# Performance work log

Hardware: AMD Instinct MI355X
Metric: run time of the kernel (lower is better)

Reference implementation:

```python
"""One layer of a hybrid decoder trunk: parallel sliding-window GQA with sinks and HGRN2 branches merged by per-channel sigmoid gates, sandwich RMSNorm, SwiGLU FFN and per-layer input embeddings.

Inputs:  x (BATCH, SEQ, D_MODEL) f32, p (DEPTH, BATCH, SEQ, 256) f32, positions (BATCH, SEQ) int32, plus per-layer parameters stacked on a leading DEPTH axis.
Output:  (BATCH, SEQ, D_MODEL)
"""
import jax, jax.numpy as jnp
from jax import lax
import numpy as np

D_MODEL = 2048
BATCH = 2
SEQ = 8192
DEPTH = 1

PLE_DIM = 256

ATTN_HEADS = 16
ATTN_KV_HEADS = 4
ATTN_HEAD_DIM = 64
ATTN_GROUP = ATTN_HEADS // ATTN_KV_HEADS
ATTN_Q_WIDTH = ATTN_HEADS * ATTN_HEAD_DIM
ATTN_KV_WIDTH = ATTN_KV_HEADS * ATTN_HEAD_DIM
WINDOW = 128
ATTN_BLOCK = 128
ROPE_THETA = 10000.0

HGRN_WIDTH = D_MODEL // 2
HGRN_EXPAND = 128
HGRN_HEADS = HGRN_WIDTH // HGRN_EXPAND
HGRN_DK = HGRN_EXPAND
HGRN_DV = HGRN_WIDTH // HGRN_HEADS
HGRN_CHUNK = 64

D_FF = ((8 * D_MODEL + 3 * 256 - 1) // (3 * 256)) * 256

RMS_EPS = 1e-6

IN_SIZES = (ATTN_Q_WIDTH, ATTN_KV_WIDTH, ATTN_KV_WIDTH,
            HGRN_HEADS * HGRN_DK, HGRN_HEADS * HGRN_DK, HGRN_HEADS * HGRN_DV, HGRN_HEADS * HGRN_DV,
            D_MODEL, D_MODEL)
IN_WIDTH = sum(IN_SIZES)


def rms_norm(x, gain):
    xf = x.astype(jnp.float32)
    y = xf * lax.rsqrt(jnp.mean(xf * xf, axis=-1, keepdims=True) + RMS_EPS)
    return (y * gain.astype(jnp.float32)).astype(x.dtype)


def rotary(t, positions):
    half = t.shape[-1] // 2
    inv_freq = ROPE_THETA ** (-jnp.arange(half, dtype=jnp.float32) / half)
    ang = positions.astype(jnp.float32)[..., None] * inv_freq
    cos = jnp.cos(ang)[:, :, None, :]
    sin = jnp.sin(ang)[:, :, None, :]
    t1 = t[..., :half].astype(jnp.float32)
    t2 = t[..., half:].astype(jnp.float32)
    return jnp.concatenate([t1 * cos - t2 * sin, t2 * cos + t1 * sin], axis=-1).astype(t.dtype)


def sliding_window_attention(q, k, v, sinks):
    B, S, _, D = q.shape
    nb = S // ATTN_BLOCK
    qb = q.reshape(B, nb, ATTN_BLOCK, ATTN_KV_HEADS, ATTN_GROUP, D)

    def band(t):
        tp = jnp.pad(t, ((0, 0), (ATTN_BLOCK, 0), (0, 0), (0, 0)))
        tb = tp.reshape(B, nb + 1, ATTN_BLOCK, ATTN_KV_HEADS, D)
        return jnp.concatenate([tb[:, :-1], tb[:, 1:]], axis=2)

    kb, vb = band(k), band(v)
    scores = jnp.einsum('bnqhgd,bnkhd->bnhgqk', qb, kb,
                        preferred_element_type=jnp.float32) * (D ** -0.5)
    qi = jnp.arange(ATTN_BLOCK)[:, None] + ATTN_BLOCK
    ki = jnp.arange(2 * ATTN_BLOCK)[None, :]
    local = (ki <= qi) & (qi - ki < WINDOW)
    not_pad = (jnp.arange(nb) > 0)[:, None, None] | (ki >= ATTN_BLOCK)[None]
    valid = local[None] & not_pad
    scores = jnp.where(valid[None, :, None, None], scores, -jnp.inf)
    sink = jnp.broadcast_to(
        sinks.astype(jnp.float32).reshape(1, 1, ATTN_KV_HEADS, ATTN_GROUP, 1, 1),
        scores.shape[:-1] + (1,))
    probs = jax.nn.softmax(jnp.concatenate([scores, sink], axis=-1), axis=-1)[..., :-1]
    out = jnp.einsum('bnhgqk,bnkhd->bnqhgd', probs.astype(v.dtype), vb)
    return out.reshape(B, S, ATTN_HEADS * D)


def hgrn2_recurrence(q, f_logit, i, lb):
    B, S = q.shape[0], q.shape[1]
    nc = S // HGRN_CHUNK
    lb = lb.astype(jnp.float32)
    z = f_logit.astype(jnp.float32)
    log_f = jnp.log(lb + (1.0 - lb) * jax.nn.sigmoid(z))
    k = (1.0 - lb) * jax.nn.sigmoid(-z)
    qf = jax.nn.silu(q.astype(jnp.float32)) * (HGRN_DK ** -0.5)
    vf = i.astype(jnp.float32)

    def to_chunks(t):
        return t.reshape(B, nc, HGRN_CHUNK, HGRN_HEADS, t.shape[-1]).transpose(1, 0, 3, 2, 4)

    qc, kc, vc = to_chunks(qf), to_chunks(k), to_chunks(vf)
    bc = jnp.cumsum(to_chunks(log_f), axis=3)
    causal = jnp.tril(jnp.ones((HGRN_CHUNK, HGRN_CHUNK), dtype=bool))

    def step(state, inp):
        q_c, k_c, v_c, b_c = inp
        b_last = b_c[:, :, -1:, :]
        o_inter = jnp.einsum('bhtk,bhkv->bhtv', q_c * jnp.exp(b_c), state)
        diff = b_c[:, :, :, None, :] - b_c[:, :, None, :, :]
        decay = jnp.exp(jnp.where(causal[:, :, None], diff, -jnp.inf))
        scores = jnp.einsum('bhtk,bhsk,bhtsk->bhts', q_c, k_c, decay)
        o_intra = jnp.einsum('bhts,bhsv->bhtv', scores, v_c)
        new_state = (jnp.exp(b_last[:, :, 0, :])[..., None] * state
                     + jnp.einsum('bhsk,bhsv->bhkv', k_c * jnp.exp(b_last - b_c), v_c))
        return new_state, o_inter + o_intra

    state0 = jnp.zeros((B, HGRN_HEADS, HGRN_DK, HGRN_DV), jnp.float32)
    _, o = lax.scan(step, state0, (qc, kc, vc, bc))
    return o.transpose(1, 0, 3, 2, 4).reshape(B, S, HGRN_HEADS, HGRN_DV).astype(q.dtype)


def setup_inputs(seed: int = 0) -> dict:
    key = jax.random.key(seed)
    ks = jax.random.split(key, 20)

    def dense(k, fan_in, fan_out):
        return jax.random.normal(k, (DEPTH, fan_in, fan_out), jnp.float32) * fan_in ** -0.5

    def gain(k, n):
        return 1.0 + 0.02 * jax.random.normal(k, (DEPTH, n), jnp.float32)

    return {
        "x": jax.random.normal(ks[0], (BATCH, SEQ, D_MODEL), jnp.float32),
        "p": jax.random.normal(ks[1], (DEPTH, BATCH, SEQ, PLE_DIM), jnp.float32),
        "positions": jnp.broadcast_to(jnp.arange(SEQ, dtype=jnp.int32), (BATCH, SEQ)),
        "g_mix_pre": gain(ks[2], D_MODEL),
        "w_in": dense(ks[3], D_MODEL, IN_WIDTH),
        "attn_sinks": jax.random.normal(ks[4], (DEPTH, ATTN_HEADS), jnp.float32),
        "hgrn_lb_logits": 0.5 * jax.random.normal(ks[5], (DEPTH + 1, HGRN_HEADS * HGRN_DK), jnp.float32),
        "hgrn_gnorm": gain(ks[6], HGRN_DV),
        "w_attn_branch": dense(ks[7], ATTN_Q_WIDTH, D_MODEL),
        "w_hgrn_branch": dense(ks[8], HGRN_HEADS * HGRN_DV, D_MODEL),
        "w_out": dense(ks[9], D_MODEL, D_MODEL),
        "g_mix_post": gain(ks[10], D_MODEL),
        "g_ffn_pre": gain(ks[11], D_MODEL),
        "w_gate_up": dense(ks[12], D_MODEL, 2 * D_FF),
        "w_down": dense(ks[13], D_FF, D_MODEL),
        "g_ffn_post": gain(ks[14], D_MODEL),
        "g_ple_pre": gain(ks[15], D_MODEL),
        "w_ple_gate": dense(ks[16], D_MODEL, D_MODEL),
        "w_ple_proj": dense(ks[17], PLE_DIM, D_MODEL),
        "g_ple_post": gain(ks[18], D_MODEL),
    }


def reference(x, p, positions, g_mix_pre, w_in, attn_sinks, hgrn_lb_logits, hgrn_gnorm,
              w_attn_branch, w_hgrn_branch, w_out, g_mix_post, g_ffn_pre, w_gate_up, w_down,
              g_ffn_post, g_ple_pre, w_ple_gate, w_ple_proj, g_ple_post):
    B, S, _ = x.shape
    split_at = np.cumsum(IN_SIZES)[:-1].tolist()
    lb_all = jnp.cumsum(jax.nn.softmax(hgrn_lb_logits.astype(jnp.float32), axis=0), axis=0)
    for layer in range(DEPTH):
        h = rms_norm(x, g_mix_pre[layer])
        proj = h @ w_in[layer]
        aq, ak, av, hq, hf, hi, hg, gate_a, gate_b = jnp.split(proj, split_at, axis=-1)

        aq = rotary(aq.reshape(B, S, ATTN_HEADS, ATTN_HEAD_DIM), positions)
        ak = rotary(ak.reshape(B, S, ATTN_KV_HEADS, ATTN_HEAD_DIM), positions)
        av = av.reshape(B, S, ATTN_KV_HEADS, ATTN_HEAD_DIM)
        y_attn = sliding_window_attention(aq, ak, av, attn_sinks[layer])

        o = hgrn2_recurrence(hq.reshape(B, S, HGRN_HEADS, HGRN_DK),
                             hf.reshape(B, S, HGRN_HEADS, HGRN_DK),
                             hi.reshape(B, S, HGRN_HEADS, HGRN_DV),
                             lb_all[layer].reshape(HGRN_HEADS, HGRN_DK))
        o = rms_norm(o, hgrn_gnorm[layer]) * jax.nn.silu(hg.reshape(B, S, HGRN_HEADS, HGRN_DV))
        y_hgrn = o.reshape(B, S, HGRN_HEADS * HGRN_DV)

        merged = (jax.nn.sigmoid(gate_a) * (y_attn @ w_attn_branch[layer])
                  + jax.nn.sigmoid(gate_b) * (y_hgrn @ w_hgrn_branch[layer]))
        x = x + rms_norm(merged @ w_out[layer], g_mix_post[layer])

        h = rms_norm(x, g_ffn_pre[layer])
        gate, up = jnp.split(h @ w_gate_up[layer], 2, axis=-1)
        x = x + rms_norm((jax.nn.silu(gate) * up) @ w_down[layer], g_ffn_post[layer])

        ple_gate = jax.nn.sigmoid(rms_norm(x, g_ple_pre[layer]) @ w_ple_gate[layer])
        e = (p[layer].astype(x.dtype) @ w_ple_proj[layer]) * ple_gate
        x = x + rms_norm(e, g_ple_post[layer])
    return x
```

## Files before the change

### kernel.hip

```cpp
#include <hip/hip_runtime.h>
#include <hip/hip_cooperative_groups.h>
#include <cstdio>
#include <cstdint>
namespace cg = cooperative_groups;

#define LAS __attribute__((address_space(3)))
typedef unsigned short bf16_t;
typedef short bf16x8 __attribute__((ext_vector_type(8)));
typedef short bf16x4 __attribute__((ext_vector_type(4)));
typedef float f32x4 __attribute__((ext_vector_type(4)));
typedef float f32x2 __attribute__((ext_vector_type(2)));
typedef unsigned u32x4 __attribute__((ext_vector_type(4)));
typedef unsigned u32x2 __attribute__((ext_vector_type(2)));

constexpr int T = 16384, SEQ = 8192, DM = 2048, INW = 9728, DFF = 5632, NGU = 11264;
constexpr float RMS_EPS = 1e-6f;
constexpr size_t MiB = 1u << 20;
constexpr size_t WS_LB = 65536;
constexpr size_t WS_WMRG = 1 * MiB, WS_WOUT = 9 * MiB, WS_WGU = 17 * MiB, WS_WDN = 61 * MiB, WS_WPG = 83 * MiB, WS_WPP = 91 * MiB;
constexpr size_t WS_HB = 92 * MiB;
constexpr size_t WS_PB = 156 * MiB;
constexpr size_t WS_ROPE = 164 * MiB;
constexpr size_t WS_DC = 164 * MiB;
constexpr size_t WS_PART = 166 * MiB;
constexpr size_t WS_BIG = 168 * MiB;
constexpr size_t WS_WIN = WS_BIG, WS_Q = 206 * MiB, WS_K = 238 * MiB, WS_VT = 246 * MiB, WS_HQ = 254 * MiB, WS_HZ = 286 * MiB, WS_HVT = 318 * MiB,
                 WS_HG = 350 * MiB, WS_GSA = 382 * MiB, WS_GSB = 446 * MiB, WS_END = 510 * MiB;
constexpr size_t WS_ST = WS_BIG;
constexpr size_t WS_MRG = WS_HQ;
constexpr size_t WS_ACT = 334 * MiB;
constexpr size_t WS_Y1 = WS_BIG;
constexpr size_t WS_Y2 = WS_BIG;
constexpr size_t WS_E0 = 334 * MiB;
constexpr size_t WS_E = WS_BIG;
constexpr size_t WS_X2 = 398 * MiB;
constexpr int LDS_BYTES = 159744;
constexpr int LDS_CTL = LDS_BYTES - 1024;

typedef float f32x2_t_ __attribute__((ext_vector_type(2)));
typedef __bf16 bf16x2_t_ __attribute__((ext_vector_type(2)));
__device__ __forceinline__ unsigned cvtpk_(float lo, float hi) { const f32x2_t_ v = {lo, hi}; const bf16x2_t_ b = __builtin_convertvector(v, bf16x2_t_); return __builtin_bit_cast(unsigned, b); }
__device__ __forceinline__ unsigned f2bf(float f) { return cvtpk_(f, f) & 0xffffu; }
__device__ __forceinline__ float bf2f(unsigned h) { return __builtin_bit_cast(float, h << 16); }
__device__ __forceinline__ unsigned pk2(float lo, float hi) { return cvtpk_(lo, hi); }
__device__ __forceinline__ unsigned f2bf_sw(float f) { unsigned u = __builtin_bit_cast(unsigned, f); return (u + 0x7fffu + ((u >> 16) & 1u)) >> 16; }
__device__ __forceinline__ unsigned pk2_sw(float lo, float hi) { return f2bf_sw(lo) | (f2bf_sw(hi) << 16); }
__device__ __forceinline__ float bflo(unsigned w) { return __builtin_bit_cast(float, w << 16); }
__device__ __forceinline__ float bfhi(unsigned w) { return __builtin_bit_cast(float, w & 0xffff0000u); }
__device__ __forceinline__ float wave_sum(float v) {
#pragma unroll
    for (int o = 1; o < 64; o <<= 1) v += __shfl_xor(v, o);
    return v;
}
__device__ __forceinline__ float sigmoidf_(float x) { return __builtin_amdgcn_rcpf(1.0f + __expf(-x)); }
__device__ __forceinline__ f32x4 mfma16(bf16x8 a, bf16x8 b, f32x4 c) { return __builtin_amdgcn_mfma_f32_16x16x32_bf16(a, b, c, 0, 0, 0); }

namespace pg8 {
constexpr int BM = 256, BK = 64, HALF = 128, HTB = HALF * BK * 2, NXCD = 8, WGM = 8;
__host__ __device__ __forceinline__ int lds_byte(int r, int c) { const int st = (r >> 4) * 2 + (c >> 5), rr = r & 15, cc = c & 31, ob = rr * 64 + cc * 2; return st * 1024 + (ob ^ (((ob >> 9) & 1) << 5)); }
__host__ __device__ __forceinline__ void stage_rc(int b, int& R, int& C) { const int st = b / 1024, sb = b % 1024, swz = sb ^ (((sb >> 9) & 1) << 5); R = (st >> 1) * 16 + swz / 64; C = (st & 1) * 32 + (swz % 64) / 2; }
__host__ __device__ __forceinline__ int perm32(int rho) { const int n = rho >> 4, i = rho & 15; return 8 * (i >> 2) + 4 * n + (i & 3); }

struct Unit { int pm, pn, koff, half; };
struct Gemm { const bf16_t* A; const bf16_t* Bt; int ld; int nt; };

struct StaticOrder {
    int nM, nN, nwg, G, c;
    __device__ void init(int M, int N, int G_, int c_) { nM = M / BM; nN = N / BM; nwg = nM * nN; G = G_; c = c_; }
    __device__ bool next(int i, Unit& u) const {
        const long L = (long)i * G + c; if (L >= nwg) return false;
        int wgid = (int)L; { const int q = nwg / NXCD, r = nwg % NXCD, xcd = wgid % NXCD, off = wgid / NXCD; wgid = (xcd < r ? xcd * (q + 1) : r * (q + 1) + (xcd - r) * q) + off; }
        const int nig = WGM * nN, gid = wgid / nig, fm = gid * WGM, gsz = (nM - fm) < WGM ? (nM - fm) : WGM;
        u.pm = fm + ((wgid % nig) % gsz); u.pn = (wgid % nig) / gsz; u.koff = 0; u.half = 0; return true;
    }
};
struct SplitKOrder {
    StaticOrder b; int kbytes;
    __device__ bool next(int i, Unit& u) const { if (!b.next(i >> 1, u)) return false; u.half = i & 1; u.koff = (i & 1) * kbytes; return true; }
};

__device__ __forceinline__ unsigned cvt_pk_bf16(float lo, float hi) { unsigned r; asm volatile("v_cvt_pk_bf16_f32 %0, %1, %2" : "=v"(r) : "v"(lo), "v"(hi)); return r; }
__device__ __forceinline__ u32x4 pack8(f32x4 a, f32x4 b) { u32x4 w; w.x = cvt_pk_bf16(a[0], a[1]); w.y = cvt_pk_bf16(a[2], a[3]); w.z = cvt_pk_bf16(b[0], b[1]); w.w = cvt_pk_bf16(b[2], b[3]); return w; }

template <class Epi, class Sched>
__device__ __forceinline__ void gemm_phase(LAS unsigned char* lds, const Gemm g, const Sched& S, const Epi& E, int tid_in) {
    int tid_ = tid_in; asm volatile("" : "+v"(tid_));
    const int tid = tid_, wid = __builtin_amdgcn_readfirstlane(tid >> 6), lane = tid & 63, wr = wid >> 2, wc = wid & 3, fr = lane & 15, fq = lane >> 4;
    const int K = g.ld, nt = g.nt;
    unsigned voffA[2], voffB[2];
#pragma unroll
    for (int i = 0; i < 2; ++i) { int R, C; stage_rc(tid * 16 + i * 8192, R, C); const int Rb = (R & ~31) + perm32(R & 31);
        voffA[i] = (unsigned)(R * K + C) * 2u; voffB[i] = (unsigned)(Rb * K + C) * 2u; }
    const size_t kstep = (size_t)(BK * 2);
    const size_t hstep = (size_t)HALF * K * 2;
    const size_t tstep = 2 * hstep;
    const unsigned ldsw = (unsigned)wid * 1024u;
    const int aoff = lds_byte(wr * 64 + fr, fq * 8), boff = lds_byte(wc * 32 + fr, fq * 8);
#define PG8_SA(b, h) (((b) * 2 + (h)) * HTB)
#define PG8_SB(b, h) ((4 + (b) * 2 + (h)) * HTB)
#define PG8_STAGE(bufoff, gbase, voff) do { _Pragma("unroll") for (int _i = 0; _i < 2; ++_i) \
        __builtin_amdgcn_global_load_lds((const unsigned*)((const char*)(gbase) + (voff)[_i]), (LAS unsigned*)(lds + (bufoff) + ldsw + _i * 8192), 16, 0, 0); } while (0)
#define PG8_LDA(dst, b, h) do { _Pragma("unroll") for (int m = 0; m < 4; ++m) _Pragma("unroll") for (int k = 0; k < 2; ++k) dst[m][k] = *(const LAS bf16x8*)(lds + PG8_SA(b, h) + aoff + m * 2048 + k * 1024); } while (0)
#define PG8_LDB(dst, b, h) do { _Pragma("unroll") for (int n = 0; n < 2; ++n) _Pragma("unroll") for (int k = 0; k < 2; ++k) dst[n][k] = *(const LAS bf16x8*)(lds + PG8_SB(b, h) + boff + n * 2048 + k * 1024); } while (0)
#define PG8_MMA(ai, bj, At, Bt) do { __builtin_amdgcn_s_setprio(1); _Pragma("unroll") for (int m = 0; m < 4; ++m) _Pragma("unroll") for (int n = 0; n < 2; ++n) _Pragma("unroll") for (int k = 0; k < 2; ++k) \
        acc[ai][bj][m][n] = __builtin_amdgcn_mfma_f32_16x16x32_bf16(Bt[n][k], At[m][k], acc[ai][bj][m][n], 0, 0, 0); __builtin_amdgcn_s_setprio(0); } while (0)
#define PG8_WAIT_V(n) asm volatile("s_waitcnt vmcnt(" #n ")" ::: "memory")
#define PG8_WAIT_L(n) asm volatile("s_waitcnt lgkmcnt(" #n ")" ::: "memory")
#define PG8_BAR __builtin_amdgcn_s_barrier()
#define PG8_SCHED __builtin_amdgcn_sched_barrier(0)
    Unit cur, nxt; int ui = 0;
    if (!S.next(0, cur)) return;
    f32x4 acc[2][2][4][2];
#pragma unroll
    for (int a = 0; a < 2; ++a)
// ... 28 lines not shown
            PG8_WAIT_V(6); PG8_WAIT_L(0); PG8_BAR; PG8_MMA(1, 0, At, B0); PG8_MMA(1, 1, At, B1); PG8_BAR; PG8_SCHED;
        }
        if (wr == 0) PG8_BAR;
        const bool keep = E(acc, cur, wr, wc, fr, fq);
        if (!has_next) break;
        if (!keep) {
#pragma unroll
            for (int a = 0; a < 2; ++a)
#pragma unroll
                for (int b = 0; b < 2; ++b)
#pragma unroll
                    for (int m = 0; m < 4; ++m)
#pragma unroll
                        for (int n = 0; n < 2; ++n) acc[a][b][m][n] = (f32x4){0.f, 0.f, 0.f, 0.f};
        }
        cur = nxt; cA = nA; cB = nB; ++ui;
        if (wr == 1) PG8_BAR;
    }
    PG8_WAIT_V(0);
    PG8_BAR;
#undef PG8_SA
#undef PG8_SB
#undef PG8_STAGE
#undef PG8_LDA
#undef PG8_LDB
#undef PG8_MMA
#undef PG8_WAIT_V
#undef PG8_WAIT_L
#undef PG8_BAR
#undef PG8_SCHED
}

struct EpiProj {
    unsigned char* ws; LAS unsigned char* lds;
    __device__ __forceinline__ bool operator()(f32x4 (&acc)[2][2][4][2], const Unit& u, int wr, int wc, int fr, int fq) const {
        const int pn = u.pn; const int row0 = u.pm * BM + wr * 64 + fr;
        if (pn < 5) {
            const float* rope = (const float*)(ws + WS_ROPE);
            const bool isq = pn < 4;
            bf16_t* O = (bf16_t*)(ws + (isq ? WS_Q : WS_K)); const int ldo = isq ? 1024 : 256, hcol = isq ? (pn * 4 + wc) * 64 : wc * 64; const float sc = isq ? 0.125f : 1.0f;
#pragma unroll
            for (int ai = 0; ai < 2; ++ai) {
                f32x4 tb[4][4];
#pragma unroll
                for (int m = 0; m < 4; ++m) { const f32x4* rp = (const f32x4*)(rope + (size_t)(row0 + ai * HALF + m * 16) * 64 + 8 * fq); tb[m][0] = rp[0]; tb[m][1] = rp[1]; tb[m][2] = rp[8]; tb[m][3] = rp[9]; }
#pragma unroll
                for (int m = 0; m < 4; ++m) {
                    const int row = row0 + ai * HALF + m * 16;
                    const f32x4 c0 = tb[m][0], c1 = tb[m][1], s0 = tb[m][2], s1 = tb[m][3];
                    const f32x4 x1a = acc[ai][0][m][0], x1b = acc[ai][0][m][1], x2a = acc[ai][1][m][0], x2b = acc[ai][1][m][1];
                    const f32x4 o1a = (x1a * c0 - x2a * s0) * sc, o1b = (x1b * c1 - x2b * s1) * sc;
                    const f32x4 o2a = (x2a * c0 + x1a * s0) * sc, o2b = (x2b * c1 + x1b * s1) * sc;
                    bf16_t* op = O + (size_t)row * ldo + hcol + 8 * fq;
                    *(u32x4*)op = pack8(o1a, o1b); *(u32x4*)(op + 32) = pack8(o2a, o2b);
                }
            }
        } else if (pn == 5 || (pn >= 14 && pn < 18)) {
            bf16_t* O = (bf16_t*)(ws + ((pn == 5) ? WS_VT : WS_HVT + (size_t)(pn - 14) * 256 * T * 2));
            LAS unsigned char* xl = lds + 131072 + (wr * 4 + wc) * 3456;
            const int lane = fr + 16 * fq;
#pragma unroll
            for (int ai = 0; ai < 2; ++ai)
#pragma unroll
                for (int bj = 0; bj < 2; ++bj)
#pragma unroll
                    for (int p = 0; p < 2; ++p) {
#pragma unroll
                        for (int mm = 0; mm < 2; ++mm)
#pragma unroll
                            for (int n = 0; n < 2; ++n)
#pragma unroll
                                for (int i = 0; i < 4; ++i)
                                    *(LAS bf16_t*)(xl + (8 * fq + 4 * n + i) * 80 + (16 * mm + fr) * 2) = (bf16_t)f2bf(acc[ai][bj][2 * p + mm][n][i]);
                        asm volatile("s_waitcnt lgkmcnt(0)" ::: "memory");
#pragma unroll
                        for (int h2 = 0; h2 < 2; ++h2) {
                            const int cl = (lane >> 2) + 16 * h2, chk = lane & 3;
                            const u32x4 v = *(const LAS u32x4*)(xl + cl * 80 + chk * 16);
                            *(u32x4*)(O + (size_t)(bj * HALF + wc * 32 + cl) * T + u.pm * BM + ai * HALF + wr * 64 + 32 * p + 8 * chk) = v;
                        }
                        asm volatile("s_waitcnt lgkmcnt(0)" ::: "memory");
                    }
        } else {
            size_t ooff; int ldo, cb; int mode;
            if (pn < 10) { ooff = WS_HQ; ldo = 1024; cb = (pn - 6) * 256; mode = 3; }
            else if (pn < 14) { ooff = WS_HZ; ldo = 1024; cb = (pn - 10) * 256; mode = 0; }
            else if (pn < 22) { ooff = WS_HG; ldo = 1024; cb = (pn - 18) * 256; mode = 2; }
            else if (pn < 30) { ooff = WS_GSA; ldo = 2048; cb = (pn - 22) * 256; mode = 1; }
            else { ooff = WS_GSB; ldo = 2048; cb = (pn - 30) * 256; mode = 1; }
            bf16_t* O = (bf16_t*)(ws + ooff);
            const float osc = (mode == 3) ? 0.08838834764831845f : 1.0f;
#pragma unroll
            for (int ai = 0; ai < 2; ++ai)
#pragma unroll
                for (int m = 0; m < 4; ++m) {
                    bf16_t* rowp = O + (size_t)(row0 + ai * HALF + m * 16) * ldo + cb + wc * 32 + 8 * fq;
#pragma unroll
                    for (int bj = 0; bj < 2; ++bj) {
                        f32x4 v[2] = {acc[ai][bj][m][0], acc[ai][bj][m][1]};
#pragma unroll
                        for (int n = 0; n < 2; ++n)
#pragma unroll
                            for (int i = 0; i < 4; ++i) { const float x = v[n][i]; const float s = sigmoidf_(x); v[n][i] = (mode == 0) ? x : (mode == 1) ? s : x * s * osc; }
                        *(u32x4*)(rowp + bj * HALF) = pack8(v[0], v[1]);
                    }
                }
        }
        return false;
    }
};
struct EpiMerged {
    const bf16_t *GSA, *GSB; bf16_t* O;
    __device__ __forceinline__ bool operator()(f32x4 (&acc)[2][2][4][2], const Unit& u, int wr, int wc, int fr, int fq) const {
        const int row0 = u.pm * BM + wr * 64 + fr, col0 = u.pn * BM + wc * 32 + 8 * fq;
#pragma unroll
        for (int ai = 0; ai < 2; ++ai) {
            u32x4 gb[4][2], ga[4][2];
#pragma unroll
            for (int m = 0; m < 4; ++m)
#pragma unroll
                for (int bj = 0; bj < 2; ++bj) {
                    const size_t off = (size_t)(row0 + ai * HALF + m * 16) * DM + col0 + bj * HALF;
                    gb[m][bj] = *(const u32x4*)(GSB + off);
                    if (u.half == 0) ga[m][bj] = *(const u32x4*)(GSA + off);
                }
#pragma unroll
            for (int m = 0; m < 4; ++m)
#pragma unroll
                for (int bj = 0; bj < 2; ++bj) {
                    const size_t off = (size_t)(row0 + ai * HALF + m * 16) * DM + col0 + bj * HALF;
                    const u32x4 sb = gb[m][bj];
                    const float fb[8] = {bflo(sb.x), bfhi(sb.x), bflo(sb.y), bfhi(sb.y), bflo(sb.z), bfhi(sb.z), bflo(sb.w), bfhi(sb.w)};
                    if (u.half == 0) {
                        const u32x4 sa = ga[m][bj];
                        const float fa[8] = {bflo(sa.x), bfhi(sa.x), bflo(sa.y), bfhi(sa.y), bflo(sa.z), bfhi(sa.z), bflo(sa.w), bfhi(sa.w)};
#pragma unroll
                        for (int n = 0; n < 2; ++n)
#pragma unroll
                            for (int i = 0; i < 4; ++i) acc[ai][bj][m][n][i] *= fa[4 * n + i] * __builtin_amdgcn_rcpf(fb[4 * n + i]);
                    } else {
                        f32x4 v0, v1;
#pragma unroll
                        for (int i = 0; i < 4; ++i) { v0[i] = acc[ai][bj][m][0][i] * fb[i]; v1[i] = acc[ai][bj][m][1][i] * fb[4 + i]; }
                        *(u32x4*)(O + off) = pack8(v0, v1);
                    }
                }
        }
        return u.half == 0;
    }
};
struct EpiRowSS {
    float* Y; float* part;
    __device__ __forceinline__ bool operator()(f32x4 (&acc)[2][2][4][2], const Unit& u, int wr, int wc, int fr, int fq) const {
        const int row0 = u.pm * BM + wr * 64 + fr, col0 = u.pn * BM + wc * 32 + 8 * fq;
#pragma unroll
        for (int ai = 0; ai < 2; ++ai)
#pragma unroll
            for (int m = 0; m < 4; ++m) {
                const int row = row0 + ai * HALF + m * 16; float ss = 0.f;
#pragma unroll
                for (int bj = 0; bj < 2; ++bj) {
                    const f32x4 v0 = acc[ai][bj][m][0], v1 = acc[ai][bj][m][1];
                    float* yp = Y + (size_t)row * DM + col0 + bj * HALF;
                    *(f32x4*)yp = v0; *(f32x4*)(yp + 4) = v1;
                    ss += (v0[0] * v0[0] + v0[1] * v0[1]) + (v0[2] * v0[2] + v0[3] * v0[3]) + (v1[0] * v1[0] + v1[1] * v1[1]) + (v1[2] * v1[2] + v1[3] * v1[3]);
                }
                ss += __shfl_xor(ss, 16); ss += __shfl_xor(ss, 32);
                if (fq == 0) part[(size_t)row * 32 + u.pn * 4 + wc] = ss;
            }
        return false;
    }
};
struct EpiRowSSb {
    bf16_t* Y; float* part;
    __device__ __forceinline__ bool operator()(f32x4 (&acc)[2][2][4][2], const Unit& u, int wr, int wc, int fr, int fq) const {
        const int row0 = u.pm * BM + wr * 64 + fr, col0 = u.pn * BM + wc * 32 + 8 * fq;
#pragma unroll
        for (int ai = 0; ai < 2; ++ai)
#pragma unroll
            for (int m = 0; m < 4; ++m) {
                const int row = row0 + ai * HALF + m * 16; float ss = 0.f;
#pragma unroll
                for (int bj = 0; bj < 2; ++bj) {
                    const f32x4 v0 = acc[ai][bj][m][0], v1 = acc[ai][bj][m][1];
                    *(u32x4*)(Y + (size_t)row * DM + col0 + bj * HALF) = pack8(v0, v1);
                    ss += (v0[0] * v0[0] + v0[1] * v0[1]) + (v0[2] * v0[2] + v0[3] * v0[3]) + (v1[0] * v1[0] + v1[1] * v1[1]) + (v1[2] * v1[2] + v1[3] * v1[3]);
                }
                ss += __shfl_xor(ss, 16); ss += __shfl_xor(ss, 32);
                if (fq == 0) part[(size_t)row * 32 + u.pn * 4 + wc] = ss;
            }
        return false;
    }
};
struct EpiSwiglu {
    bf16_t* O;
    __device__ __forceinline__ bool operator()(f32x4 (&acc)[2][2][4][2], const Unit& u, int wr, int wc, int fr, int fq) const {
        const int row0 = u.pm * BM + wr * 64 + fr, col0 = u.pn * HALF + wc * 32 + 8 * fq;
#pragma unroll
        for (int ai = 0; ai < 2; ++ai)
#pragma unroll
            for (int m = 0; m < 4; ++m) {
                f32x4 v[2];
#pragma unroll
                for (int n = 0; n < 2; ++n)
#pragma unroll
                    for (int i = 0; i < 4; ++i) { const float gx = acc[ai][0][m][n][i]; v[n][i] = gx * sigmoidf_(gx) * acc[ai][1][m][n][i]; }
                *(u32x4*)(O + (size_t)(row0 + ai * HALF + m * 16) * DFF + col0) = pack8(v[0], v[1]);
            }
        return false;
    }
};
struct EpiE0 {
    bf16_t* E0;
    __device__ __forceinline__ bool operator()(f32x4 (&acc)[2][2][4][2], const Unit& u, int wr, int wc, int fr, int fq) const {
        const int row0 = u.pm * BM + wr * 64 + fr, col0 = u.pn * BM + wc * 32 + 8 * fq;
#pragma unroll
        for (int ai = 0; ai < 2; ++ai)
#pragma unroll
            for (int m = 0; m < 4; ++m)
#pragma unroll
                for (int bj = 0; bj < 2; ++bj)
                    *(u32x4*)(E0 + (size_t)(row0 + ai * HALF + m * 16) * DM + col0 + bj * HALF) = pack8(acc[ai][bj][m][0], acc[ai][bj][m][1]);
        return false;
    }
};
struct EpiPle {
    const bf16_t* E0; bf16_t* Y; float* part;
    __device__ __forceinline__ bool operator()(f32x4 (&acc)[2][2][4][2], const Unit& u, int wr, int wc, int fr, int fq) const {
        const int row0 = u.pm * BM + wr * 64 + fr, col0 = u.pn * BM + wc * 32 + 8 * fq;
#pragma unroll
        for (int ai = 0; ai < 2; ++ai)
#pragma unroll
            for (int m = 0; m < 4; ++m) {
                const int row = row0 + ai * HALF + m * 16; float ss = 0.f;
#pragma unroll
                for (int bj = 0; bj < 2; ++bj) {
                    const size_t off = (size_t)row * DM + col0 + bj * HALF;
                    const u32x4 eb = *(const u32x4*)(E0 + off);
                    const float fe[8] = {bflo(eb.x), bfhi(eb.x), bflo(eb.y), bfhi(eb.y), bflo(eb.z), bfhi(eb.z), bflo(eb.w), bfhi(eb.w)};
                    f32x4 v[2];
#pragma unroll
                    for (int n = 0; n < 2; ++n)
#pragma unroll
                        for (int i = 0; i < 4; ++i) { const float e = fe[4 * n + i] * sigmoidf_(acc[ai][bj][m][n][i]); v[n][i] = e; ss += e * e; }
                    *(u32x4*)(Y + off) = pack8(v[0], v[1]);
                }
                ss += __shfl_xor(ss, 16); ss += __shfl_xor(ss, 32);
                if (fq == 0) part[(size_t)row * 32 + u.pn * 4 + wc] = ss;
            }
        return false;
    }
};
}

__device__ __forceinline__ void transpose_item(const float* W, int N, bf16_t* WT, int dst_ld, int dst_row0, int dst_k0, int k0, int n0, LAS float* scr, int lane) {
#pragma unroll 8
    for (int i = 0; i < 32; ++i) { const int kk = 2 * i + (lane >> 5); scr[kk * 33 + (lane & 31)] = W[(size_t)(k0 + kk) * N + n0 + (lane & 31)]; }
    asm volatile("s_waitcnt lgkmcnt(0)" ::: "memory");
    const int c = lane & 7;
#pragma unroll
    for (int j = 0; j < 4; ++j) { const int n = (lane >> 3) + 8 * j; const LAS float* s = scr + (8 * c) * 33 + n;
        u32x4 o; o.x = pk2(s[0 * 33], s[1 * 33]); o.y = pk2(s[2 * 33], s[3 * 33]); o.z = pk2(s[4 * 33], s[5 * 33]); o.w = pk2(s[6 * 33], s[7 * 33]);
        *(u32x4*)(WT + (size_t)(dst_row0 + n) * dst_ld + dst_k0 + 8 * c) = o; }
    asm volatile("s_waitcnt lgkmcnt(0)" ::: "memory");
}
__device__ __forceinline__ void rms_row_to_bf16(const float* xrow, const float* gain, bf16_t* orow, int lane) {
    const f32x4* xr = (const f32x4*)xrow + lane; const f32x4* gr = (const f32x4*)gain + lane;
    f32x4 v[8]; float s = 0.f;
#pragma unroll
    for (int j = 0; j < 8; ++j) { v[j] = xr[64 * j]; s += (v[j][0] * v[j][0] + v[j][1] * v[j][1]) + (v[j][2] * v[j][2] + v[j][3] * v[j][3]); }
    const float rstd = rsqrtf(wave_sum(s) * (1.0f / DM) + RMS_EPS);
    u32x2* o8 = (u32x2*)orow + lane;
#pragma unroll
    for (int j = 0; j < 8; ++j) { const f32x4 g = gr[64 * j]; u32x2 w; w.x = pk2(v[j][0] * rstd * g[0], v[j][1] * rstd * g[1]); w.y = pk2(v[j][2] * rstd * g[2], v[j][3] * rstd * g[3]); o8[64 * j] = w; }
}
template <bool XIB, bool XOB> __device__ __forceinline__ void rowpass(const bf16_t* Y, const float* part, const void* Xin, void* Xout, const float* g_post, const float* g_pre, bf16_t* Hout, int gw, int ngw, int lane_) {
    int lane = lane_; asm volatile("" : "+v"(lane));
    f32x4 gp[8];
// ... 362 lines not shown
    }
    __syncthreads();
    __builtin_amdgcn_fence(__ATOMIC_ACQUIRE, "agent");
    asm volatile("s_waitcnt vmcnt(0)" ::: "memory");
}

#ifndef PHASE_MASK
#define PHASE_MASK 0xFFFFF
#endif
#ifndef REP_MASK
#define REP_MASK 0
#endif
#define PH(k) if constexpr ((PHASE_MASK >> (k)) & 1) _Pragma("nounroll") for (int rep_ = 0; rep_ < ((((REP_MASK) >> (k)) & 1) ? 2 : 1); ++rep_)
constexpr int IT_IN = 32 * 304, IT_GU = 32 * 352, IT_DN = 88 * 64, IT_SQ = 32 * 64, IT_BR = 16 * 64, IT_PP = 4 * 64;
constexpr int IT_REST = IT_DN + 2 * IT_SQ + 2 * IT_BR + IT_PP;
struct Args { const float* in[20]; float* out; unsigned char* ws; };
enum { I_X = 0, I_P, I_POS, I_GMIXPRE, I_WIN, I_SINKS, I_LBL, I_GNORM, I_WATT, I_WHGRN, I_WOUT, I_GMIXPOST, I_GFFNPRE, I_WGU, I_WDN, I_GFFNPOST, I_GPLEPRE, I_WPG, I_WPP, I_GPLEPOST };

__device__ __forceinline__ int my_lane_() { int l; asm volatile("v_mbcnt_lo_u32_b32 %0, -1, 0\n\tv_mbcnt_hi_u32_b32 %0, -1, %0" : "=v"(l)); return l; }
__device__ __forceinline__ void* ldptr(LAS unsigned long long* PT, int k) {
    const unsigned long long v = PT[k];
    const unsigned lo = __builtin_amdgcn_readfirstlane((unsigned)v), hi = __builtin_amdgcn_readfirstlane((unsigned)(v >> 32));
    return (void*)(__attribute__((address_space(1))) void*)(((unsigned long long)hi << 32) | lo);
}
__global__ void __launch_bounds__(512, 2) fwd_megakernel(Args a) {
    extern __shared__ __attribute__((aligned(16))) unsigned char lds_raw[];
    LAS unsigned char* lds = (LAS unsigned char*)lds_raw;
    cg::grid_group grid = cg::this_grid();
    const int G = gridDim.x, bid = blockIdx.x, ngw = G * 8;
    const int wave_s = __builtin_amdgcn_readfirstlane((int)threadIdx.x >> 6);
#define MYLANE my_lane_()
#define MYTID (wave_s * 64 + MYLANE)
#define PH_IDS int tid_l = MYTID; asm volatile("" : "+v"(tid_l)); const int tid = tid_l, lane = tid & 63, wave = __builtin_amdgcn_readfirstlane(tid >> 6), gw = bid * 8 + wave; (void)lane; (void)gw;
    LAS unsigned long long* PT = (LAS unsigned long long*)(lds + LDS_CTL + 64);
    volatile LAS unsigned* XST = (volatile LAS unsigned*)(lds + LDS_CTL);
    if (threadIdx.x == 0) {
#pragma unroll
        for (int i = 0; i < 20; ++i) PT[i] = (unsigned long long)a.in[i];
        PT[20] = (unsigned long long)a.out; PT[21] = (unsigned long long)a.ws;
        XST[0] = 0u; XST[1] = 0u;
        (void)xb_add((unsigned*)a.ws + XB_XCNT(xb_xcc_id()), 1u);
    }
    __syncthreads();
#define GSYNC xcd_barrier((unsigned*)ws, XST, MYTID == 0)
#define LDP(k) ldptr(PT, (k))
#define INF(k) ((const float*)LDP(k))
#define OUTP ((float*)LDP(20))
    unsigned char* ws = (unsigned char*)LDP(21);
#define WIN ((bf16_t*)(ws + WS_WIN))
#define WMRG ((bf16_t*)(ws + WS_WMRG))
#define WOUT ((bf16_t*)(ws + WS_WOUT))
#define WGU ((bf16_t*)(ws + WS_WGU))
#define WDN ((bf16_t*)(ws + WS_WDN))
#define WPG ((bf16_t*)(ws + WS_WPG))
#define WPP ((bf16_t*)(ws + WS_WPP))
#define HB ((bf16_t*)(ws + WS_HB))
#define PB ((bf16_t*)(ws + WS_PB))
#define ROPE ((float*)(ws + WS_ROPE))
#define LB ((float*)(ws + WS_LB))
#define DC ((float*)(ws + WS_DC))
#define PART ((float*)(ws + WS_PART))
#define Qb ((bf16_t*)(ws + WS_Q))
#define Kb ((bf16_t*)(ws + WS_K))
#define VT ((bf16_t*)(ws + WS_VT))
#define HQ ((bf16_t*)(ws + WS_HQ))
#define HZ ((bf16_t*)(ws + WS_HZ))
#define HVT ((bf16_t*)(ws + WS_HVT))
#define HG ((bf16_t*)(ws + WS_HG))
#define GSA ((bf16_t*)(ws + WS_GSA))
#define GSB ((bf16_t*)(ws + WS_GSB))
#define STb ((bf16_t*)(ws + WS_ST))
#define MRG ((bf16_t*)(ws + WS_MRG))
#define ACT ((bf16_t*)(ws + WS_ACT))
#define Y1 ((bf16_t*)(ws + WS_Y1))
#define Y2 ((bf16_t*)(ws + WS_Y2))
#define E0 ((bf16_t*)(ws + WS_E0))
#define EB ((bf16_t*)(ws + WS_E))
#define U ((bf16_t*)OUTP)

    PH(0) { PH_IDS
        LAS float* scr = (LAS float*)(lds + wave * 16384);
        for (int it = gw; it < IT_IN + IT_GU; it += ngw) {
            int r = it;
            if (r < IT_IN) { const int kb = r / 304, nb = r % 304, n0 = 32 * nb; int dr = n0;
                if (n0 < 1280) { const int pn = n0 >> 8, c = n0 & 255, head = c >> 6, hf = (c & 63) >> 5; dr = pn * 256 + 128 * hf + head * 32; }
                transpose_item(INF(I_WIN), INW, WIN, 2048, dr, 64 * kb, 64 * kb, n0, scr, lane); continue; } r -= IT_IN;
            { const int kb = r / 352, nb = r % 352, n0 = 32 * nb; const int up = n0 >= DFF, j = up ? n0 - DFF : n0; const int dr = (j >> 7) * 256 + 128 * up + (j & 127);
                transpose_item(INF(I_WGU), NGU, WGU, 2048, dr, 64 * kb, 64 * kb, n0, scr, lane); }
        }
        for (int m = gw; m < T; m += ngw) rms_row_to_bf16(INF(I_X) + (size_t)m * DM, INF(I_GMIXPRE), HB + (size_t)m * DM, lane);
        const int gt = bid * 512 + tid, ngt = G * 512;
        const int* pos = (const int*)INF(I_POS);
        for (int i = gt; i < T * 32; i += ngt) { const int t = i >> 5, d = i & 31;
            const float invf = powf(10000.0f, -(float)d * (1.0f / 32.0f)); const float ang = (float)pos[t] * invf;
            const double rev = (double)ang * 0.15915494309189535; const float fr = (float)(rev - rint(rev));
            ROPE[(size_t)t * 64 + d] = __builtin_amdgcn_cosf(fr); ROPE[(size_t)t * 64 + 32 + d] = __builtin_amdgcn_sinf(fr); }
        for (int i = gt; i < 1024; i += ngt) { const float l0 = INF(I_LBL)[i], l1 = INF(I_LBL)[1024 + i]; LB[i] = 1.0f / (1.0f + expf(l1 - l0)); }
    }
    GSYNC;
    if (G > (1 << 20)) grid.sync();

    PH(1) {
        pg8::Gemm g{HB, WIN, 2048, 32}; pg8::StaticOrder S; S.init(T, INW, G, bid);
        pg8::EpiProj E{ws, lds};
        pg8::gemm_phase(lds, g, S, E, MYTID);
        const int rem = ((T / 256) * (INW / 256)) % G;
        if (rem == 0 || bid >= rem) { PH_IDS (void)gw;
            LAS float* scr = (LAS float*)(lds + wave * 16384);
            const int first = (rem == 0 ? bid : bid - rem) * 8 + wave, step = (rem == 0 ? G : G - rem) * 8;
            {
                const int gt2 = (rem == 0 ? bid : bid - rem) * 512 + tid, ngt2 = (rem == 0 ? G : G - rem) * 512;
                for (int i = gt2; i < T * 64; i += ngt2) { const f32x4 v = ((const f32x4*)INF(I_P))[i]; u32x2 w; w.x = pk2(v[0], v[1]); w.y = pk2(v[2], v[3]); ((u32x2*)PB)[i] = w; }
            }
            for (int it = first; it < IT_REST; it += step) {
                int r = it;
                if (r < IT_DN) { const int kb = r / 64, nb = r % 64; transpose_item(INF(I_WDN), DM, WDN, DFF, 32 * nb, 64 * kb, 64 * kb, 32 * nb, scr, lane); continue; } r -= IT_DN;
                if (r < IT_SQ) { const int kb = r / 64, nb = r % 64; transpose_item(INF(I_WOUT), DM, WOUT, 2048, 32 * nb, 64 * kb, 64 * kb, 32 * nb, scr, lane); continue; } r -= IT_SQ;
                if (r < IT_SQ) { const int kb = r / 64, nb = r % 64; transpose_item(INF(I_WPG), DM, WPG, 2048, 32 * nb, 64 * kb, 64 * kb, 32 * nb, scr, lane); continue; } r -= IT_SQ;
                if (r < IT_BR) { const int kb = r / 64, nb = r % 64; transpose_item(INF(I_WATT), DM, WMRG, 2048, 32 * nb, 64 * kb, 64 * kb, 32 * nb, scr, lane); continue; } r -= IT_BR;
                if (r < IT_BR) { const int kb = r / 64, nb = r % 64; transpose_item(INF(I_WHGRN), DM, WMRG, 2048, 32 * nb, 1024 + 64 * kb, 64 * kb, 32 * nb, scr, lane); continue; } r -= IT_BR;
                { const int kb = r / 64, nb = r % 64; transpose_item(INF(I_WPP), DM, WPP, 256, 32 * nb, 64 * kb, 64 * kb, 32 * nb, scr, lane); }
            }
        }
    }
    GSYNC;

    PH(2) {
        { PH_IDS (void)wave; attn_units(lds, Qb, Kb, VT, INF(I_SINKS), HB, bid, G, tid); }
        { PH_IDS (void)wave; hgrn_passA_units(lds, HZ, HVT, LB, U, DC, bid, G, tid); }
    }
    GSYNC;

    PH(3) { PH_IDS
        const int gt = bid * 512 + tid, ngt = G * 512;
        for (int item = gt; item < 16 * 128 * 64; item += ngt) {
            const int kp = item & 63, dv = (item >> 6) & 127, bh = item >> 13;
            f32x2 s = {0.f, 0.f};
            const unsigned* up = (const unsigned*)(U + (size_t)bh * 128 * 16384 + (size_t)dv * 128) + kp;
            const f32x2* dp = (const f32x2*)(DC + (size_t)bh * 128 * 128) + kp;
            unsigned* sp = (unsigned*)(STb + (size_t)bh * 128 * 16384 + (size_t)dv * 128) + kp;
#pragma unroll 8
            for (int c = 0; c < 128; ++c) {
                sp[(size_t)c * 8192] = pk2(s[0], s[1]);
                const unsigned ub = up[(size_t)c * 8192]; const f32x2 u = {bflo(ub), bfhi(ub)}, d = dp[(size_t)c * 64];
                s = d * s + u;
            }
        }
    }
    GSYNC;

    PH(4) { PH_IDS
        bf16_t* YC = HB;
        for (int it = bid; it < 2048; it += G) { const int h = it & 7, c = (it >> 3) & 127, b = it >> 10;
            hgrn_passC(lds, HQ, HZ, HVT, HG, LB, STb, INF(I_GNORM), YC, b, c, h, tid); }
    }
    GSYNC;

    PH(5) {
        pg8::Gemm g{HB, WMRG, 2048, 16}; pg8::SplitKOrder S; S.b.init(T, DM, G, bid); S.kbytes = 1024 * 2;
        pg8::EpiMerged E{GSA, GSB, MRG};
        pg8::gemm_phase(lds, g, S, E, MYTID);
    }
    GSYNC;

    PH(6) {
        pg8::Gemm g{MRG, WOUT, 2048, 32}; pg8::StaticOrder S; S.init(T, DM, G, bid);
        pg8::EpiRowSSb E{Y1, PART};
        pg8::gemm_phase(lds, g, S, E, MYTID);
    }
    GSYNC;

    PH(7) { PH_IDS rowpass<false, true>(Y1, PART, INF(I_X), OUTP, INF(I_GMIXPOST), INF(I_GFFNPRE), HB, gw, ngw, lane); }
    GSYNC;

    PH(8) {
        pg8::Gemm g{HB, WGU, 2048, 32}; pg8::StaticOrder S; S.init(T, NGU, G, bid);
        pg8::EpiSwiglu E{ACT};
        pg8::gemm_phase(lds, g, S, E, MYTID);
    }
    GSYNC;

    PH(9) {
        pg8::Gemm g{ACT, WDN, DFF, DFF / 64}; pg8::StaticOrder S; S.init(T, DM, G, bid);
        pg8::EpiRowSSb E{Y2, PART};
        pg8::gemm_phase(lds, g, S, E, MYTID);
    }
    GSYNC;

    PH(10) { PH_IDS rowpass<true, true>(Y2, PART, OUTP, (void*)(ws + WS_X2), INF(I_GFFNPOST), INF(I_GPLEPRE), HB, gw, ngw, lane); }
    GSYNC;

    PH(11) {
        pg8::Gemm g{PB, WPP, 256, 4}; pg8::StaticOrder S; S.init(T, DM, G, bid);
        pg8::EpiE0 E{E0};
        pg8::gemm_phase(lds, g, S, E, MYTID);
    }
    __builtin_amdgcn_sched_barrier(0);
    PH(12) {
        pg8::Gemm g{HB, WPG, 2048, 32}; pg8::StaticOrder S; S.init(T, DM, G, bid);
        pg8::EpiPle E{E0, EB, PART};
        pg8::gemm_phase(lds, g, S, E, MYTID);
    }
    GSYNC;

    PH(13) { PH_IDS rowpass<true, false>(EB, PART, (const void*)(ws + WS_X2), OUTP, INF(I_GPLEPOST), nullptr, nullptr, gw, ngw, lane); }
}

extern "C" void kernel_launch(void* const* d_in, const int* in_sizes, int n_in, void* d_out, int out_size, void* d_ws, size_t ws_size, hipStream_t stream) {
    static int grid = 0;
    if (grid == 0) {
        if (n_in != 20 || out_size != T * DM || ws_size < WS_END) { fprintf(stderr, "kernel_launch: unexpected shapes (n_in %d out %d ws %zu)\n", n_in, out_size, ws_size); grid = -1; return; }
        int dev = 0, cus = 0, per_cu = 0;
        hipGetDevice(&dev); hipDeviceGetAttribute(&cus, hipDeviceAttributeMultiprocessorCount, dev);
        if (hipFuncSetAttribute((const void*)fwd_megakernel, hipFuncAttributeMaxDynamicSharedMemorySize, LDS_BYTES) != hipSuccess) { fprintf(stderr, "kernel_launch: hipFuncSetAttribute failed\n"); grid = -1; return; }
        if (hipOccupancyMaxActiveBlocksPerMultiprocessor(&per_cu, (const void*)fwd_megakernel, 512, LDS_BYTES) != hipSuccess || per_cu < 1) { fprintf(stderr, "kernel_launch: occupancy query gave %d\n", per_cu); per_cu = 1; }
        (void)hipGetLastError();
        grid = cus * 1;
        fprintf(stderr, "kernel_launch: grid %d (cus %d, per_cu %d)\n", grid, cus, per_cu);
    }
    if (grid < 0) return;
    if (hipMemsetAsync(d_ws, 0, 16384, stream) != hipSuccess) { fprintf(stderr, "kernel_launch: memset failed\n"); return; }
    Args a{};
    for (int i = 0; i < 20; ++i) a.in[i] = (const float*)d_in[i];
    a.out = (float*)d_out; a.ws = (unsigned char*)d_ws;
    void* args[] = {&a};
    hipError_t e = hipLaunchCooperativeKernel((const void*)fwd_megakernel, dim3(grid), dim3(512), args, LDS_BYTES, stream);
    if (e != hipSuccess) fprintf(stderr, "kernel_launch: cooperative launch failed: %s\n", hipGetErrorString(e));
}
```

Baseline: 2.181 ms.

## Use buffer stores in GEMM epilogues and drop LDS transpose staging

Replaces global pointer stores in all GEMM epilogues with raw buffer stores through a single buffer resource descriptor over the workspace, using 32-bit offsets. The transposed V/HGRN-V epilogue no longer stages through LDS; it writes scalar bf16 elements straight to column-major global memory. That frees the LDS scratch region, so the LDS allocation shrinks and the control block moves. The aim is fewer 64-bit address computations and no LDS round trips or waits in epilogues. The trade-off is that the transposed path now issues many uncoalesced 2-byte stores, and 32-bit offsets must cover the workspace.

```diff
diff --git a/kernel.hip b/kernel.hip
--- a/kernel.hip
+++ b/kernel.hip
@@ -34,8 +34,7 @@
 constexpr size_t WS_E0 = 334 * MiB;
 constexpr size_t WS_E = WS_BIG;
 constexpr size_t WS_X2 = 398 * MiB;
-constexpr int LDS_BYTES = 159744;
-constexpr int LDS_CTL = LDS_BYTES - 1024;
+constexpr int LDS_BYTES = 147456;
 
 typedef float f32x2_t_ __attribute__((ext_vector_type(2)));
 typedef __bf16 bf16x2_t_ __attribute__((ext_vector_type(2)));
@@ -80,6 +79,8 @@
 };
 
 __device__ __forceinline__ unsigned cvt_pk_bf16(float lo, float hi) { unsigned r; asm volatile("v_cvt_pk_bf16_f32 %0, %1, %2" : "=v"(r) : "v"(lo), "v"(hi)); return r; }
+typedef __amdgpu_buffer_rsrc_t rsrc_t;
+__device__ __forceinline__ void st16w(rsrc_t rs, size_t off, u32x4 v) { __builtin_amdgcn_raw_buffer_store_b128(v, rs, (unsigned)off, 0, 16); }
 __device__ __forceinline__ u32x4 pack8(f32x4 a, f32x4 b) { u32x4 w; w.x = cvt_pk_bf16(a[0], a[1]); w.y = cvt_pk_bf16(a[2], a[3]); w.z = cvt_pk_bf16(b[0], b[1]); w.w = cvt_pk_bf16(b[2], b[3]); return w; }
 
 template <class Epi, class Sched>
@@ -174,13 +175,13 @@
 }
 
 struct EpiProj {
-    unsigned char* ws; LAS unsigned char* lds;
+    unsigned char* ws; rsrc_t rs;
     __device__ __forceinline__ bool operator()(f32x4 (&acc)[2][2][4][2], const Unit& u, int wr, int wc, int fr, int fq) const {
         const int pn = u.pn; const int row0 = u.pm * BM + wr * 64 + fr;
         if (pn < 5) {
             const float* rope = (const float*)(ws + WS_ROPE);
             const bool isq = pn < 4;
-            bf16_t* O = (bf16_t*)(ws + (isq ? WS_Q : WS_K)); const int ldo = isq ? 1024 : 256, hcol = isq ? (pn * 4 + wc) * 64 : wc * 64; const float sc = isq ? 0.125f : 1.0f;
+            const size_t obase = isq ? WS_Q : WS_K; const int ldo = isq ? 1024 : 256, hcol = isq ? (pn * 4 + wc) * 64 : wc * 64; const float sc = isq ? 0.125f : 1.0f;
 #pragma unroll
             for (int ai = 0; ai < 2; ++ai) {
                 f32x4 tb[4][4];
@@ -193,35 +194,24 @@
                     const f32x4 x1a = acc[ai][0][m][0], x1b = acc[ai][0][m][1], x2a = acc[ai][1][m][0], x2b = acc[ai][1][m][1];
                     const f32x4 o1a = (x1a * c0 - x2a * s0) * sc, o1b = (x1b * c1 - x2b * s1) * sc;
                     const f32x4 o2a = (x2a * c0 + x1a * s0) * sc, o2b = (x2b * c1 + x1b * s1) * sc;
-                    bf16_t* op = O + (size_t)row * ldo + hcol + 8 * fq;
-                    *(u32x4*)op = pack8(o1a, o1b); *(u32x4*)(op + 32) = pack8(o2a, o2b);
+                    const size_t oo = obase + ((size_t)row * ldo + hcol + 8 * fq) * 2;
+                    st16w(rs, oo, pack8(o1a, o1b)); st16w(rs, oo + 64, pack8(o2a, o2b));
                 }
             }
         } else if (pn == 5 || (pn >= 14 && pn < 18)) {
             bf16_t* O = (bf16_t*)(ws + ((pn == 5) ? WS_VT : WS_HVT + (size_t)(pn - 14) * 256 * T * 2));
-            LAS unsigned char* xl = lds + 131072 + (wr * 4 + wc) * 3456;
-            const int lane = fr + 16 * fq;
-#pragma unroll
-            for (int ai = 0; ai < 2; ++ai)
-#pragma unroll
-                for (int bj = 0; bj < 2; ++bj)
-#pragma unroll
-                    for (int p = 0; p < 2; ++p) {
-#pragma unroll
-                        for (int mm = 0; mm < 2; ++mm)
-#pragma unroll
-                            for (int n = 0; n < 2; ++n)
-#pragma unroll
-                                for (int i = 0; i < 4; ++i)
-                                    *(LAS bf16_t*)(xl + (8 * fq + 4 * n + i) * 80 + (16 * mm + fr) * 2) = (bf16_t)f2bf(acc[ai][bj][2 * p + mm][n][i]);
-                        asm volatile("s_waitcnt lgkmcnt(0)" ::: "memory");
-#pragma unroll
-                        for (int h2 = 0; h2 < 2; ++h2) {
-                            const int cl = (lane >> 2) + 16 * h2, chk = lane & 3;
-                            const u32x4 v = *(const LAS u32x4*)(xl + cl * 80 + chk * 16);
-                            *(u32x4*)(O + (size_t)(bj * HALF + wc * 32 + cl) * T + u.pm * BM + ai * HALF + wr * 64 + 32 * p + 8 * chk) = v;
-                        }
-                        asm volatile("s_waitcnt lgkmcnt(0)" ::: "memory");
+#pragma unroll
+            for (int bj = 0; bj < 2; ++bj)
+#pragma unroll
+                for (int n = 0; n < 2; ++n)
+#pragma unroll
+                    for (int i = 0; i < 4; ++i) {
+                        const int col = bj * HALF + wc * 32 + 8 * fq + 4 * n + i;
+                        bf16_t* op = O + (size_t)col * T + row0;
+#pragma unroll
+                        for (int ai = 0; ai < 2; ++ai)
+#pragma unroll
+                            for (int m = 0; m < 4; ++m) op[ai * HALF + m * 16] = (bf16_t)f2bf(acc[ai][bj][m][n][i]);
                     }
         } else {
             size_t ooff; int ldo, cb; int mode;
@@ -230,13 +220,13 @@
             else if (pn < 22) { ooff = WS_HG; ldo = 1024; cb = (pn - 18) * 256; mode = 2; }
             else if (pn < 30) { ooff = WS_GSA; ldo = 2048; cb = (pn - 22) * 256; mode = 1; }
             else { ooff = WS_GSB; ldo = 2048; cb = (pn - 30) * 256; mode = 1; }
-            bf16_t* O = (bf16_t*)(ws + ooff);
+
             const float osc = (mode == 3) ? 0.08838834764831845f : 1.0f;
 #pragma unroll
             for (int ai = 0; ai < 2; ++ai)
 #pragma unroll
                 for (int m = 0; m < 4; ++m) {
-                    bf16_t* rowp = O + (size_t)(row0 + ai * HALF + m * 16) * ldo + cb + wc * 32 + 8 * fq;
+                    const size_t rowo = ooff + ((size_t)(row0 + ai * HALF + m * 16) * ldo + cb + wc * 32 + 8 * fq) * 2;
 #pragma unroll
                     for (int bj = 0; bj < 2; ++bj) {
                         f32x4 v[2] = {acc[ai][bj][m][0], acc[ai][bj][m][1]};
@@ -244,7 +234,7 @@
                         for (int n = 0; n < 2; ++n)
 #pragma unroll
                             for (int i = 0; i < 4; ++i) { const float x = v[n][i]; const float s = sigmoidf_(x); v[n][i] = (mode == 0) ? x : (mode == 1) ? s : x * s * osc; }
-                        *(u32x4*)(rowp + bj * HALF) = pack8(v[0], v[1]);
+                        st16w(rs, rowo + bj * HALF * 2, pack8(v[0], v[1]));
                     }
                 }
         }
@@ -252,7 +242,7 @@
     }
 };
 struct EpiMerged {
-    const bf16_t *GSA, *GSB; bf16_t* O;
+    const bf16_t *GSA, *GSB; rsrc_t rs;
     __device__ __forceinline__ bool operator()(f32x4 (&acc)[2][2][4][2], const Unit& u, int wr, int wc, int fr, int fq) const {
         const int row0 = u.pm * BM + wr * 64 + fr, col0 = u.pn * BM + wc * 32 + 8 * fq;
 #pragma unroll
@@ -284,7 +274,7 @@
                         f32x4 v0, v1;
 #pragma unroll
                         for (int i = 0; i < 4; ++i) { v0[i] = acc[ai][bj][m][0][i] * fb[i]; v1[i] = acc[ai][bj][m][1][i] * fb[4 + i]; }
-                        *(u32x4*)(O + off) = pack8(v0, v1);
+                        st16w(rs, WS_MRG + off * 2, pack8(v0, v1));
                     }
                 }
         }
@@ -314,7 +304,7 @@
     }
 };
 struct EpiRowSSb {
-    bf16_t* Y; float* part;
+    size_t ybase; float* part; rsrc_t rs;
     __device__ __forceinline__ bool operator()(f32x4 (&acc)[2][2][4][2], const Unit& u, int wr, int wc, int fr, int fq) const {
         const int row0 = u.pm * BM + wr * 64 + fr, col0 = u.pn * BM + wc * 32 + 8 * fq;
 #pragma unroll
@@ -325,7 +315,7 @@
 #pragma unroll
                 for (int bj = 0; bj < 2; ++bj) {
                     const f32x4 v0 = acc[ai][bj][m][0], v1 = acc[ai][bj][m][1];
-                    *(u32x4*)(Y + (size_t)row * DM + col0 + bj * HALF) = pack8(v0, v1);
+                    st16w(rs, ybase + ((size_t)row * DM + col0 + bj * HALF) * 2, pack8(v0, v1));
                     ss += (v0[0] * v0[0] + v0[1] * v0[1]) + (v0[2] * v0[2] + v0[3] * v0[3]) + (v1[0] * v1[0] + v1[1] * v1[1]) + (v1[2] * v1[2] + v1[3] * v1[3]);
                 }
                 ss += __shfl_xor(ss, 16); ss += __shfl_xor(ss, 32);
@@ -335,7 +325,7 @@
     }
 };
 struct EpiSwiglu {
-    bf16_t* O;
+    rsrc_t rs;
     __device__ __forceinline__ bool operator()(f32x4 (&acc)[2][2][4][2], const Unit& u, int wr, int wc, int fr, int fq) const {
         const int row0 = u.pm * BM + wr * 64 + fr, col0 = u.pn * HALF + wc * 32 + 8 * fq;
 #pragma unroll
@@ -347,13 +337,13 @@
                 for (int n = 0; n < 2; ++n)
 #pragma unroll
                     for (int i = 0; i < 4; ++i) { const float gx = acc[ai][0][m][n][i]; v[n][i] = gx * sigmoidf_(gx) * acc[ai][1][m][n][i]; }
-                *(u32x4*)(O + (size_t)(row0 + ai * HALF + m * 16) * DFF + col0) = pack8(v[0], v[1]);
+                st16w(rs, WS_ACT + ((size_t)(row0 + ai * HALF + m * 16) * DFF + col0) * 2, pack8(v[0], v[1]));
             }
         return false;
     }
 };
 struct EpiE0 {
-    bf16_t* E0;
+    rsrc_t rs;
     __device__ __forceinline__ bool operator()(f32x4 (&acc)[2][2][4][2], const Unit& u, int wr, int wc, int fr, int fq) const {
         const int row0 = u.pm * BM + wr * 64 + fr, col0 = u.pn * BM + wc * 32 + 8 * fq;
 #pragma unroll
@@ -362,12 +352,12 @@
             for (int m = 0; m < 4; ++m)
 #pragma unroll
                 for (int bj = 0; bj < 2; ++bj)
-                    *(u32x4*)(E0 + (size_t)(row0 + ai * HALF + m * 16) * DM + col0 + bj * HALF) = pack8(acc[ai][bj][m][0], acc[ai][bj][m][1]);
+                    st16w(rs, WS_E0 + ((size_t)(row0 + ai * HALF + m * 16) * DM + col0 + bj * HALF) * 2, pack8(acc[ai][bj][m][0], acc[ai][bj][m][1]));
         return false;
     }
 };
 struct EpiPle {
-    const bf16_t* E0; bf16_t* Y; float* part;
+    const bf16_t* E0; rsrc_t rs; float* part;
     __device__ __forceinline__ bool operator()(f32x4 (&acc)[2][2][4][2], const Unit& u, int wr, int wc, int fr, int fq) const {
         const int row0 = u.pm * BM + wr * 64 + fr, col0 = u.pn * BM + wc * 32 + 8 * fq;
 #pragma unroll
@@ -385,7 +375,7 @@
                     for (int n = 0; n < 2; ++n)
 #pragma unroll
                         for (int i = 0; i < 4; ++i) { const float e = fe[4 * n + i] * sigmoidf_(acc[ai][bj][m][n][i]); v[n][i] = e; ss += e * e; }
-                    *(u32x4*)(Y + off) = pack8(v[0], v[1]);
+                    st16w(rs, WS_E + off * 2, pack8(v[0], v[1]));
                 }
                 ss += __shfl_xor(ss, 16); ss += __shfl_xor(ss, 32);
                 if (fq == 0) part[(size_t)row * 32 + u.pn * 4 + wc] = ss;
@@ -814,8 +804,8 @@
 #define MYLANE my_lane_()
 #define MYTID (wave_s * 64 + MYLANE)
 #define PH_IDS int tid_l = MYTID; asm volatile("" : "+v"(tid_l)); const int tid = tid_l, lane = tid & 63, wave = __builtin_amdgcn_readfirstlane(tid >> 6), gw = bid * 8 + wave; (void)lane; (void)gw;
-    LAS unsigned long long* PT = (LAS unsigned long long*)(lds + LDS_CTL + 64);
-    volatile LAS unsigned* XST = (volatile LAS unsigned*)(lds + LDS_CTL);
+    LAS unsigned long long* PT = (LAS unsigned long long*)(lds + 146432 + 64);
+    volatile LAS unsigned* XST = (volatile LAS unsigned*)(lds + 146432);
     if (threadIdx.x == 0) {
 #pragma unroll
         for (int i = 0; i < 20; ++i) PT[i] = (unsigned long long)a.in[i];
@@ -829,6 +819,7 @@
 #define INF(k) ((const float*)LDP(k))
 #define OUTP ((float*)LDP(20))
     unsigned char* ws = (unsigned char*)LDP(21);
+#define RS __builtin_amdgcn_make_buffer_rsrc(ws, 0, 0x7fffffff, 0x00020000)
 #define WIN ((bf16_t*)(ws + WS_WIN))
 #define WMRG ((bf16_t*)(ws + WS_WMRG))
 #define WOUT ((bf16_t*)(ws + WS_WOUT))
@@ -884,7 +875,7 @@
 
     PH(1) {
         pg8::Gemm g{HB, WIN, 2048, 32}; pg8::StaticOrder S; S.init(T, INW, G, bid);
-        pg8::EpiProj E{ws, lds};
+        pg8::EpiProj E{ws, RS};
         pg8::gemm_phase(lds, g, S, E, MYTID);
         const int rem = ((T / 256) * (INW / 256)) % G;
         if (rem == 0 || bid >= rem) { PH_IDS (void)gw;
@@ -940,14 +931,14 @@
 
     PH(5) {
         pg8::Gemm g{HB, WMRG, 2048, 16}; pg8::SplitKOrder S; S.b.init(T, DM, G, bid); S.kbytes = 1024 * 2;
-        pg8::EpiMerged E{GSA, GSB, MRG};
+        pg8::EpiMerged E{GSA, GSB, RS};
         pg8::gemm_phase(lds, g, S, E, MYTID);
     }
     GSYNC;
 
     PH(6) {
         pg8::Gemm g{MRG, WOUT, 2048, 32}; pg8::StaticOrder S; S.init(T, DM, G, bid);
-        pg8::EpiRowSSb E{Y1, PART};
+        pg8::EpiRowSSb E{WS_Y1, PART, RS};
         pg8::gemm_phase(lds, g, S, E, MYTID);
     }
     GSYNC;
@@ -957,14 +948,14 @@
 
     PH(8) {
         pg8::Gemm g{HB, WGU, 2048, 32}; pg8::StaticOrder S; S.init(T, NGU, G, bid);
-        pg8::EpiSwiglu E{ACT};
+        pg8::EpiSwiglu E{RS};
         pg8::gemm_phase(lds, g, S, E, MYTID);
     }
     GSYNC;
 
     PH(9) {
         pg8::Gemm g{ACT, WDN, DFF, DFF / 64}; pg8::StaticOrder S; S.init(T, DM, G, bid);
-        pg8::EpiRowSSb E{Y2, PART};
+        pg8::EpiRowSSb E{WS_Y2, PART, RS};
         pg8::gemm_phase(lds, g, S, E, MYTID);
     }
     GSYNC;
@@ -974,13 +965,13 @@
 
     PH(11) {
         pg8::Gemm g{PB, WPP, 256, 4}; pg8::StaticOrder S; S.init(T, DM, G, bid);
-        pg8::EpiE0 E{E0};
+        pg8::EpiE0 E{RS};
         pg8::gemm_phase(lds, g, S, E, MYTID);
     }
     __builtin_amdgcn_sched_barrier(0);
     PH(12) {
         pg8::Gemm g{HB, WPG, 2048, 32}; pg8::StaticOrder S; S.init(T, DM, G, bid);
-        pg8::EpiPle E{E0, EB, PART};
+        pg8::EpiPle E{E0, RS, PART};
         pg8::gemm_phase(lds, g, S, E, MYTID);
     }
     GSYNC;
```

After: 2.180 ms. Within noise of the previous version (-0.0%).
